# Kernel tuning notes

Hardware: AMD Instinct MI355X
Metric: run time of the kernel (lower is better)

The kernel has to match this reference:

```python
import math
import jax
import jax.numpy as jnp
from jax import lax

D_MODEL = 1024
BATCH = 4
SEQ = 8192
DEPTH = 4
DEC_BATCH = 16
DEC_SEQ = 64
PAST_LEN = 4096

CHUNK = 64
N_MIXERS = 4
Q_BLOCK = 128
NORM_EPS = 1e-6
ROPE_THETA = 10000.0
NEG_INF = -1e30
D_FF = 4 * D_MODEL

S5_GROUP = 16
S5_GROUPS = D_MODEL // S5_GROUP
S5_STATE = 64
S5_SCAN_BLOCK = 128
S5_DT_MIN = 1e-3
S5_DT_MAX = 1e-1

DIFF_HEADS = 8
DIFF_DH = D_MODEL // (2 * DIFF_HEADS)
DIFF_LAYER = 1
LAMBDA_INIT = 0.8 - 0.6 * math.exp(-0.3 * DIFF_LAYER)

MLA_HEADS = 16
MLA_Q_RANK = 256
MLA_KV_RANK = 128
MLA_NOPE = 64
MLA_ROPE = 32
MLA_V = 64
MLA_SCALE = (MLA_NOPE + MLA_ROPE) ** -0.5

SGU_CHUNK = 128
SGU_WIDTH = 2 * D_MODEL
SGU_GROUPS = 8
SGU_GDIM = SGU_WIDTH // SGU_GROUPS


def rmsnorm(x, g):
    xf = x.astype(jnp.float32)
    y = xf * lax.rsqrt(jnp.mean(xf * xf, axis=-1, keepdims=True) + NORM_EPS)
    return (y * g.astype(jnp.float32)).astype(x.dtype)


def modulate(x, g, shift, scale):
    return rmsnorm(x, g) * (1.0 + scale[:, None, :]) + shift[:, None, :]


def rope(x, pos):
    half = x.shape[-1] // 2
    inv_freq = ROPE_THETA ** (-jnp.arange(half, dtype=jnp.float32) / half)
    ang = pos.astype(jnp.float32)[:, None] * inv_freq[None, :]
    cos = jnp.cos(ang)[:, None, :]
    sin = jnp.sin(ang)[:, None, :]
    xf = x.astype(jnp.float32)
    x1, x2 = xf[..., :half], xf[..., half:]
    return jnp.concatenate([x1 * cos - x2 * sin, x1 * sin + x2 * cos], axis=-1).astype(x.dtype)


def block_causal_sweep(fn, q_parts, seq_len):
    nb = seq_len // Q_BLOCK
    key_chunk = jnp.arange(seq_len) // CHUNK

    def to_blocks(a):
        return jnp.moveaxis(a.reshape((a.shape[0], nb, Q_BLOCK) + a.shape[2:]), 1, 0)

    def body(args):
        j, qs = args
        q_chunk = (j * Q_BLOCK + jnp.arange(Q_BLOCK)) // CHUNK
        mask = key_chunk[None, :] <= q_chunk[:, None]
        return fn(qs, mask)

    out = lax.map(body, (jnp.arange(nb), tuple(to_blocks(a) for a in q_parts)))
    out = jnp.moveaxis(out, 0, 1)
    return out.reshape((out.shape[0], seq_len) + out.shape[3:])


def _lin_combine(e1, e2):
    a1, b1 = e1
    a2, b2 = e2
    return a1 * a2, a2 * b1 + b2


def s5_mixer(h, h0_re, h0_im, a_re, a_im, b_re, b_im, c_re, c_im, d, log_dt, w_glu_a, w_glu_b):
    B, L, _ = h.shape
    f32 = jnp.float32
    lam = lax.complex(a_re.astype(f32), a_im.astype(f32))
    dt = jnp.exp(log_dt.astype(f32))[:, None]
    a_bar = jnp.exp(lam * dt)
    b_bar = ((a_bar - 1.0) / lam)[..., None] * lax.complex(b_re.astype(f32), b_im.astype(f32))
    c_mat = lax.complex(c_re.astype(f32), c_im.astype(f32))
    u = h.astype(f32).reshape(B, L, S5_GROUPS, S5_GROUP)
    if h0_re is None:
        h0 = jnp.zeros((B, S5_GROUPS, S5_STATE), jnp.complex64)
    else:
        h0 = lax.complex(h0_re.astype(f32), h0_im.astype(f32))
    T = S5_SCAN_BLOCK if L % S5_SCAN_BLOCK == 0 else L
    ub = jnp.moveaxis(u.reshape(B, L // T, T, S5_GROUPS, S5_GROUP), 1, 0)

    def block(hc, u_blk):
        bu = jnp.einsum('gpc,btgc->btgp', b_bar, u_blk.astype(jnp.complex64))
        bu = bu.at[:, 0].add(a_bar * hc)
        a = jnp.broadcast_to(a_bar, bu.shape)
        _, hs = lax.associative_scan(_lin_combine, (a, bu), axis=1)
        y = jnp.real(jnp.einsum('gcp,btgp->btgc', c_mat, hs))
        return hs[:, -1], y

    h_last, ys = lax.scan(block, h0, ub)
    y = jnp.moveaxis(ys, 0, 1).reshape(B, L, D_MODEL) + d.astype(f32) * h.astype(f32)
    z = jax.nn.gelu(y).astype(h.dtype)
    out = (z @ w_glu_a) * jax.nn.sigmoid(z @ w_glu_b)
    return out, jnp.real(h_last).astype(h.dtype), jnp.imag(h_last).astype(h.dtype)


def diff_core(q, k, v, lam, mask):
    s = jnp.einsum('bqhcd,bkhcd->bhcqk', q, k, preferred_element_type=jnp.float32) * (DIFF_DH ** -0.5)
    if mask is not None:
        s = jnp.where(mask, s, NEG_INF)
    p = jax.nn.softmax(s, axis=-1)
    a = p[:, :, 0] - lam * p[:, :, 1]
    return jnp.einsum('bhqk,bkhe->bqhe', a, v).astype(v.dtype)


def diff_attn_mixer(h, pos, cache_k, cache_v, w_qkv, lq1, lk1, lq2, lk2, g_sub, w_o):
    B, L, _ = h.shape
    q, k, v = jnp.split(h @ w_qkv, 3, axis=-1)
    q = rope(q.reshape(B, L, 2 * DIFF_HEADS, DIFF_DH), pos).reshape(B, L, DIFF_HEADS, 2, DIFF_DH)
    k = rope(k.reshape(B, L, 2 * DIFF_HEADS, DIFF_DH), pos).reshape(B, L, DIFF_HEADS, 2, DIFF_DH)
    v = v.reshape(B, L, DIFF_HEADS, 2 * DIFF_DH)
    f32 = jnp.float32
    lam = (jnp.exp(jnp.sum(lq1.astype(f32) * lk1.astype(f32)))
           - jnp.exp(jnp.sum(lq2.astype(f32) * lk2.astype(f32))) + LAMBDA_INIT)
    if cache_k is None:
        o = block_causal_sweep(lambda qs, m: diff_core(qs[0], k, v, lam, m), (q,), L)
    else:
        P = cache_k.shape[1]
        k_all = jnp.concatenate([cache_k.reshape(B, P, DIFF_HEADS, 2, DIFF_DH), k], axis=1)
        v_all = jnp.concatenate([cache_v, v], axis=1)
        o = diff_core(q, k_all, v_all, lam, None)
    o = rmsnorm(o, g_sub) * (1.0 - LAMBDA_INIT)
    out = o.reshape(B, L, D_MODEL) @ w_o
    return out, k.reshape(B, L, DIFF_HEADS, 2 * DIFF_DH), v


def mla_core(q_nope, q_rope, k_nope, k_rope, v, mask):
    s = (jnp.einsum('bqhn,bkhn->bhqk', q_nope, k_nope, preferred_element_type=jnp.float32)
         + jnp.einsum('bqhe,bke->bhqk', q_rope, k_rope, preferred_element_type=jnp.float32)) * MLA_SCALE
    if mask is not None:
        s = jnp.where(mask, s, NEG_INF)
    p = jax.nn.softmax(s, axis=-1)
    return jnp.einsum('bhqk,bkhv->bqhv', p, v).astype(v.dtype)


def mla_mixer(h, pos, cache_ckv, cache_krope, w_dq, g_q, w_uq, w_dkv, g_kv, w_uk, w_uv, w_o):
    B, L, _ = h.shape
    q = (rmsnorm(h @ w_dq, g_q) @ w_uq).reshape(B, L, MLA_HEADS, MLA_NOPE + MLA_ROPE)
    q_nope = q[..., :MLA_NOPE]
    q_rope = rope(q[..., MLA_NOPE:], pos)
    kv = h @ w_dkv
    ckv = rmsnorm(kv[..., :MLA_KV_RANK], g_kv)
    krope = rope(kv[..., None, MLA_KV_RANK:], pos)[:, :, 0]
    if cache_ckv is None:
        ckv_all, krope_all = ckv, krope
    else:
        ckv_all = jnp.concatenate([cache_ckv, ckv], axis=1)
        krope_all = jnp.concatenate([cache_krope, krope], axis=1)
    k_nope = jnp.einsum('bkr,rhn->bkhn', ckv_all, w_uk)
    v = jnp.einsum('bkr,rhv->bkhv', ckv_all, w_uv)
    if cache_ckv is None:
        o = block_causal_sweep(lambda qs, m: mla_core(qs[0], qs[1], k_nope, krope_all, v, m),
                               (q_nope, q_rope), L)
    else:
        o = mla_core(q_nope, q_rope, k_nope, krope_all, v, None)
    out = o.reshape(B, L, MLA_HEADS * MLA_V) @ w_o
    return out, ckv, krope


def sgu_mixer(h, w_in, g_v, w_s, b_s, w_out):
    B, L, _ = h.shape
    u, v = jnp.split(jax.nn.gelu(h @ w_in), 2, axis=-1)
    v = rmsnorm(v, g_v)
    T = min(L, SGU_CHUNK)
    vb = v.reshape(B, L // T, T, SGU_GROUPS, SGU_GDIM)
    w = jnp.tril(w_s[:, :T, :T])
    sv = jnp.einsum('gts,bnsgd->bntgd', w, vb) + b_s[:, :T].T[:, :, None]
    out = (u * sv.reshape(B, L, SGU_WIDTH)) @ w_out
    return out, v


def sq_relu_mlp(h, w_up, w_down):
    return jnp.square(jax.nn.relu(h @ w_up)) @ w_down


def run_trunk(x, c, pos, past, p):
    new = {}
    cond = jax.nn.silu(c)
    for i in range(DEPTH):
        mod = cond @ p['w_ada'][i] + p['b_ada'][i]
        sh1, sc1, gt1, sh2, sc2, gt2 = jnp.split(mod, 6, axis=-1)
        h = modulate(x, p['g_mix'][i], sh1, sc1)
        kind = i % N_MIXERS
        if kind == 0:
            h0_re = None if past is None else past['s5_re']
            h0_im = None if past is None else past['s5_im']
            out, new['s5_re'], new['s5_im'] = s5_mixer(
                h, h0_re, h0_im, p['s5_a_re'], p['s5_a_im'], p['s5_b_re'], p['s5_b_im'],
                p['s5_c_re'], p['s5_c_im'], p['s5_d'], p['s5_log_dt'], p['s5_w_glu_a'], p['s5_w_glu_b'])
        elif kind == 1:
            ck = None if past is None else past['diff_k']
            cv = None if past is None else past['diff_v']
            out, new['diff_k'], new['diff_v'] = diff_attn_mixer(
                h, pos, ck, cv, p['diff_w_qkv'], p['diff_lambda_q1'], p['diff_lambda_k1'],
                p['diff_lambda_q2'], p['diff_lambda_k2'], p['diff_g_sub'], p['diff_w_o'])
        elif kind == 2:
            cc = None if past is None else past['mla_ckv']
            cr = None if past is None else past['mla_krope']
            out, new['mla_ckv'], new['mla_krope'] = mla_mixer(
                h, pos, cc, cr, p['mla_w_dq'], p['mla_g_q'], p['mla_w_uq'], p['mla_w_dkv'],
                p['mla_g_kv'], p['mla_w_uk'], p['mla_w_uv'], p['mla_w_o'])
        else:
            out, new['sgu_v'] = sgu_mixer(h, p['sgu_w_in'], p['sgu_g_v'], p['sgu_w_s'],
                                          p['sgu_b_s'], p['sgu_w_out'])
        x = x + (1.0 + gt1)[:, None, :] * out
        h = modulate(x, p['g_ffn'][i], sh2, sc2)
        x = x + (1.0 + gt2)[:, None, :] * sq_relu_mlp(h, p['w_up'][i], p['w_down'][i])
    return rmsnorm(x, p['g_final']), new


def setup_inputs(seed: int = 0) -> dict:
    key = jax.random.key(seed)
    keys = list(jax.random.split(key, 64))
    f32 = jnp.float32
    counter = [0]

    def nxt():
        k = keys[counter[0]]
        counter[0] += 1
        return k

    def nrm(shape, scale=1.0):
        return jax.random.normal(nxt(), shape, f32) * scale

# ... rest of the reference not shown
```

## Files before the change

### kernel.hip

```cpp
#include <hip/hip_runtime.h>
#include <hip/hip_cooperative_groups.h>
#include <stdint.h>
#include <stdio.h>
namespace cg = cooperative_groups;

#ifndef MK_SINGLE
#define MK_SINGLE 1
#endif

typedef unsigned short bf16_t;
typedef __attribute__((ext_vector_type(8))) short bf16x8;
typedef __attribute__((ext_vector_type(4))) short s16x4;
typedef __attribute__((ext_vector_type(4))) unsigned u32x4;
typedef __attribute__((ext_vector_type(16))) float f32x16;
typedef __bf16 bf2_t __attribute__((ext_vector_type(2)));
typedef float fl2_t __attribute__((ext_vector_type(2)));
#define DI __device__ __forceinline__
#define MFMA(a, b, c) __builtin_amdgcn_mfma_f32_32x32x16_bf16((a), (b), (c), 0, 0, 0)

constexpr int NTP = 32768, NTS = 1024, NT = 33792;
constexpr int SLK = 4160;
constexpr int KROWS = 99328;
constexpr float NORM_EPS = 1e-6f;
constexpr float LAMBDA_INIT = 0.35550906759096933f;
// ... 60 lines not shown
DI int pos_of(int row) { return row < NTP ? (row & 8191) : 4096 + ((row - NTP) & 63); }
DI int krow_of(int row) { return row < NTP ? row : NTP + ((row - NTP) >> 6) * SLK + 4096 + ((row - NTP) & 63); }
DI void rope_cs(int pos, float invf, float& c, float& s) {
  double t = (double)pos * (double)invf * 0.15915494309189535;
  t -= __builtin_rint(t);
  float ft = (float)t;
  c = __builtin_amdgcn_cosf(ft);
  s = __builtin_amdgcn_sinf(ft);
}
DI float wave_sum(float v) {
#pragma unroll
  for (int o = 32; o > 0; o >>= 1) v += __shfl_xor(v, o);
  return v;
}

constexpr int LST = 72;
template <class AF, class BF, class EPI>
DI void gemm_tile(bf16_t* smem, AF af, BF bf, int nkt, EPI epi) {
  const int tid = threadIdx.x, lane = tid & 63, wave = tid >> 6;
  const int wm = wave >> 1, wn = wave & 1, r = lane & 31, h = lane >> 5;
  bf16_t* sA = smem;
  bf16_t* sB = smem + 2 * 128 * LST;
  f32x16 acc[2][2];
#pragma unroll
  for (int a = 0; a < 2; ++a)
#pragma unroll
    for (int b = 0; b < 2; ++b)
#pragma unroll
      for (int i = 0; i < 16; ++i) acc[a][b][i] = 0.f;
  const int lr = tid >> 3, lc = (tid & 7) * 8;
  uint4 ra[4], rb[4];
#pragma unroll
  for (int i = 0; i < 4; ++i) {
    ra[i] = *(const uint4*)(af(lr + 32 * i, 0) + lc);
    rb[i] = *(const uint4*)(bf(lr + 32 * i, 0) + lc);
  }
#pragma unroll
  for (int i = 0; i < 4; ++i) {
    *(uint4*)(sA + (lr + 32 * i) * LST + lc) = ra[i];
    *(uint4*)(sB + (lr + 32 * i) * LST + lc) = rb[i];
  }
  __syncthreads();
  for (int kt = 0; kt < nkt; ++kt) {
    const bool more = (kt + 1 < nkt);
    if (more) {
#pragma unroll
      for (int i = 0; i < 4; ++i) {
        ra[i] = *(const uint4*)(af(lr + 32 * i, kt + 1) + lc);
        rb[i] = *(const uint4*)(bf(lr + 32 * i, kt + 1) + lc);
      }
    }
    const bf16_t* pa = sA + (kt & 1) * 128 * LST + (wm * 64 + r) * LST + h * 8;
    const bf16_t* pb = sB + (kt & 1) * 128 * LST + (wn * 64 + r) * LST + h * 8;
#pragma unroll
    for (int ks = 0; ks < 4; ++ks) {
      bf16x8 a0 = *(const bf16x8*)(pa + ks * 16);
      bf16x8 a1 = *(const bf16x8*)(pa + 32 * LST + ks * 16);
      bf16x8 b0 = *(const bf16x8*)(pb + ks * 16);
      bf16x8 b1 = *(const bf16x8*)(pb + 32 * LST + ks * 16);
      acc[0][0] = MFMA(a0, b0, acc[0][0]);
      acc[0][1] = MFMA(a0, b1, acc[0][1]);
      acc[1][0] = MFMA(a1, b0, acc[1][0]);
      acc[1][1] = MFMA(a1, b1, acc[1][1]);
    }
    if (more) {
      const int nb = ((kt + 1) & 1) * 128 * LST;
#pragma unroll
      for (int i = 0; i < 4; ++i) {
        *(uint4*)(sA + nb + (lr + 32 * i) * LST + lc) = ra[i];
        *(uint4*)(sB + nb + (lr + 32 * i) * LST + lc) = rb[i];
      }
    }
    __syncthreads();
  }
#pragma unroll
  for (int mi = 0; mi < 2; ++mi)
#pragma unroll
    for (int g = 0; g < 4; ++g) {
      float4 v0 = {acc[mi][0][4 * g], acc[mi][0][4 * g + 1], acc[mi][0][4 * g + 2], acc[mi][0][4 * g + 3]};
      float4 v1 = {acc[mi][1][4 * g], acc[mi][1][4 * g + 1], acc[mi][1][4 * g + 2], acc[mi][1][4 * g + 3]};
      epi(wm * 64 + mi * 32 + 8 * g + 4 * h, wn * 64 + r, v0, v1);
      __builtin_amdgcn_sched_barrier(0);
    }
}

DI float f4get(const float4& v, int j) { return j == 0 ? v.x : (j == 1 ? v.y : (j == 2 ? v.z : v.w)); }

template <class F>
DI void prep_w(bf16_t* dst, int K, int N, int ld, F colsrc) {
  const long total = (long)N * (K / 8);
  for (long idx = (long)blockIdx.x * 256 + threadIdx.x; idx < total; idx += (long)gridDim.x * 256) {
    const int n = (int)(idx % N);
    const int kg = (int)(idx / N);
    const float* s = colsrc(n);
    uint4 o = {0u, 0u, 0u, 0u};
    if (s) {
      s += (long)kg * 8 * ld;
      float v0 = s[0], v1 = s[(long)ld], v2 = s[2l * ld], v3 = s[3l * ld], v4 = s[4l * ld], v5 = s[5l * ld], v6 = s[6l * ld], v7 = s[7l * ld];
      o.x = pack2(v0, v1); o.y = pack2(v2, v3); o.z = pack2(v4, v5); o.w = pack2(v6, v7);
    }
    *(uint4*)(dst + (long)n * K + kg * 8) = o;
  }
}

DI void phase0(const P& p, float* smf) {
  unsigned char* ws = p.ws;
  const int gt = blockIdx.x * 256 + threadIdx.x, gs = gridDim.x * 256;
  {
    float* modp = (float*)(ws + W_MODP);
    for (int it = blockIdx.x; it < 768; it += gridDim.x) {
      const int kc = it / 96, ch = it % 96;
      __syncthreads();
      for (int e = threadIdx.x; e < 20 * 128; e += 256) {
        const int m = e >> 7, k = e & 127;
        const float c = (m < 4) ? p.in[2][m * 1024 + kc * 128 + k] : p.in[3][(m - 4) * 1024 + kc * 128 + k];
        smf[k * 20 + m] = c / (1.f + __expf(-c));
      }
      __syncthreads();
      const int n = ch * 256 + threadIdx.x;
      const int layer = n / 6144, col = n % 6144;
      const float* w = p.in[10] + ((long)(layer * 1024 + kc * 128)) * 6144 + col;
      float acc[20];
#pragma unroll
      for (int m = 0; m < 20; ++m) acc[m] = 0.f;
      for (int k = 0; k < 128; ++k) {
        const float wv = w[(long)k * 6144];
#pragma unroll
        for (int m = 0; m < 20; ++m) acc[m] += smf[k * 20 + m] * wv;
      }
#pragma unroll
      for (int m = 0; m < 20; ++m) modp[(long)(kc * 20 + m) * 24576 + n] = acc[m];
    }
  }
  {
    float2* ap = (float2*)(ws + W_AP);
    for (int idx = gt; idx < 64 * 65 * 64; idx += gs) {
      const int g = idx / (65 * 64), tau = (idx / 64) % 65, pp = idx & 63;
      const float dt = expf(p.in[24][g]);
      const float are = p.in[17][g * 64 + pp], aim = p.in[18][g * 64 + pp];
      const float mag = expf(are * dt * (float)tau);
      double t = (double)aim * (double)dt * (double)tau * 0.15915494309189535;
      t -= __builtin_rint(t);
      const float ft = (float)t;
      ap[idx] = make_float2(mag * __builtin_amdgcn_cosf(ft), mag * __builtin_amdgcn_sinf(ft));
    }
    float2* bb = (float2*)(ws + W_BBAR);
    for (int idx = gt; idx < 64 * 64 * 16; idx += gs) {
      const int g = idx / 1024, pp = (idx >> 4) & 63;
      const float dt = expf(p.in[24][g]);
      const float are = p.in[17][g * 64 + pp], aim = p.in[18][g * 64 + pp];
      const float mag = expf(are * dt);
      double t = (double)aim * (double)dt * 0.15915494309189535;
      t -= __builtin_rint(t);
      const float ft = (float)t;
      const float nr = mag * __builtin_amdgcn_cosf(ft) - 1.f, ni = mag * __builtin_amdgcn_sinf(ft);
      const float den = are * are + aim * aim;
      const float qr = (nr * are + ni * aim) / den, qi = (ni * are - nr * aim) / den;
      const float br = p.in[19][idx], bi = p.in[20][idx];
      bb[idx] = make_float2(qr * br - qi * bi, qr * bi + qi * br);
    }
  }
  if (gt == 0) {
    float s1 = 0.f, s2 = 0.f;
    for (int i = 0; i < 64; ++i) { s1 += p.in[28][i] * p.in[29][i]; s2 += p.in[30][i] * p.in[31][i]; }
    *(float*)(ws + W_LAM) = expf(s1) - expf(s2) + LAMBDA_INIT;
  }
// ... 168 lines not shown
        hr = nr; hi = ni;
      }
      p.out[O_S5RP + (bb * 64 + g) * 64 + pp] = hr;
      p.out[O_S5IP + (bb * 64 + g) * 64 + pp] = hi;
    } else {
      const int b = bb - 4;
      const long n = (long)g * 640 + 512 + b;
      float hr = p.in[4][(b * 64 + g) * 64 + pp], hi = p.in[5][(b * 64 + g) * 64 + pp];
      HG[n * 1152 + 1024 + pp] = f2bf(hr);
      HG[n * 1152 + 1088 + pp] = f2bf(hi);
      const float sr = sloc[n * 128 + pp], si = sloc[n * 128 + 64 + pp];
      p.out[O_S5RS + (b * 64 + g) * 64 + pp] = a.x * hr - a.y * hi + sr;
      p.out[O_S5IS + (b * 64 + g) * 64 + pp] = a.x * hi + a.y * hr + si;
    }
  }
}

DI const float* mod_ptr(const P& p, int layer, int k) { return (const float*)(p.ws + W_MOD) + layer * 6144 + k * 1024; }

DI void phase_s5a(const P& p, bf16_t* smem) {
  const bf16_t* HG = (const bf16_t*)(p.ws + W_BIG + B_HG);
  const bf16_t* ME = (const bf16_t*)(p.ws + W_MEND);
  float* sloc = (float*)(p.ws + W_BIG + B_SLOC);
  for (int t = blockIdx.x; t < 64 * 5; t += gridDim.x) {
    const int g = t / 5, mi = t % 5;
    const bf16_t* a0 = HG + (long)(g * 640 + mi * 128) * 1152;
    const bf16_t* b0 = ME + (long)g * 128 * 1024;
    float* o = sloc + (long)(g * 640 + mi * 128) * 128;
    gemm_tile(smem, [=](int r, int kt) { return a0 + (long)r * 1152 + kt * 64; }, [=](int r, int kt) { return b0 + (long)r * 1024 + kt * 64; }, 16,
              [=](int row0, int col, float4 v0, float4 v1) {
#pragma unroll
                for (int j = 0; j < 4; ++j) {
                  o[(long)(row0 + j) * 128 + col] = f4get(v0, j);
                  o[(long)(row0 + j) * 128 + col + 32] = f4get(v1, j);
                }
              });
  }
}

DI void phase_s5b(const P& p, bf16_t* smem) {
  const bf16_t* HG = (const bf16_t*)(p.ws + W_BIG + B_HG);
  const bf16_t* E = (const bf16_t*)(p.ws + W_E);
  const bf16_t* CH = (const bf16_t*)(p.ws + W_CH);
  bf16_t* Z = (bf16_t*)(p.ws + W_BIG + B_Z);
  for (int t = blockIdx.x; t < 64 * 5 * 8; t += gridDim.x) {
    const int g = t / 40, mi = (t % 40) >> 3, j = 7 - (t & 7);
    const int nE = 2 * j + 2;
    const bf16_t* a0 = HG + (long)(g * 640 + mi * 128) * 1152;
    const bf16_t* e0 = E + (long)g * 16 * 2048;
    const bf16_t* c0 = CH + ((long)g * 1024 + j * 128) * 128;
    gemm_tile(smem,
              [=](int r, int kt) { const int k = kt < nE ? kt : 16 + kt - nE; return a0 + (long)r * 1152 + k * 64; },
              [=](int r, int kt) -> const bf16_t* {
                if (kt < nE) { const int tt = 8 * j + (r >> 4), co = r & 15; return e0 + co * 2048 + (63 - tt) * 16 + kt * 64; }
                return c0 + (long)r * 128 + (kt - nE) * 64;
              },
              nE + 2,
              [=](int row0, int col, float4 v0, float4 v1) {
#pragma unroll
                for (int q = 0; q < 4; ++q) {
                  const int n = mi * 128 + row0 + q;
                  if (n < 528) {
                    const int c0_ = col, c1_ = col + 32;
                    const long tok0 = (long)n * 64 + 8 * j + (c0_ >> 4), tok1 = (long)n * 64 + 8 * j + (c1_ >> 4);
                    Z[tok0 * 1024 + g * 16 + (c0_ & 15)] = f2bf(gelu_t(f4get(v0, q)));
                    Z[tok1 * 1024 + g * 16 + (c1_ & 15)] = f2bf(gelu_t(f4get(v1, q)));
                  }
                }
              });
  }
}

template <class EPI>
DI void run_gemm(bf16_t* smem, const bf16_t* A, int lda, const bf16_t* B, int ldb, int mtiles, int ntiles, int nkt, EPI epi) {
  for (int t = blockIdx.x; t < mtiles * ntiles; t += gridDim.x) {
    const int mt = t / ntiles, nt = t % ntiles;
    const bf16_t* a0 = A + (long)mt * 128 * lda;
    const bf16_t* b0 = B + (long)nt * 128 * ldb;
    gemm_tile(smem, [=](int r, int kt) { return a0 + (long)r * lda + kt * 64; }, [=](int r, int kt) { return b0 + (long)r * ldb + kt * 64; }, nkt,
              [=](int row0, int col, float4 v0, float4 v1) { epi(mt * 128 + row0, nt * 128 + col, v0, v1); });
  }
}

DI void resid_add(const P& p, const float* gate, int row0, int col, float4 v0, float4 v1) {
  const float* gb = gate + (long)batch_of(row0) * 24576;
  const float g0 = 1.f + gb[col], g1 = 1.f + gb[col + 32];
#pragma unroll
  for (int j = 0; j < 4; ++j) {
    float* x = p.out + (long)(row0 + j) * 1024;
    x[col] += g0 * f4get(v0, j);
    x[col + 32] += g1 * f4get(v1, j);
  }
}

DI void phase_glu(const P& p, bf16_t* smem) {
  const float* gate = mod_ptr(p, 0, 2);
  run_gemm(smem, (const bf16_t*)(p.ws + W_BIG + B_Z), 1024, (const bf16_t*)(p.ws + W_GLU), 1024, 264, 16, 16,
           [=](int row0, int col, float4 v0, float4 v1) {
             const int oc = (col >> 6) * 32 + (col & 31);
             const float g0 = 1.f + gate[(long)batch_of(row0) * 24576 + oc];
#pragma unroll
             for (int j = 0; j < 4; ++j) {
               float* x = p.out + (long)(row0 + j) * 1024 + oc;
               *x += g0 * f4get(v0, j) * sigmoid_f(f4get(v1, j));
             }
           });
}

DI void phase_mlp_up(const P& p, bf16_t* smem, int layer) {
  bf16_t* act = (bf16_t*)(p.ws + W_BIG + B_ACT);
  run_gemm(smem, (const bf16_t*)(p.ws + W_H), 1024, (const bf16_t*)(p.ws + W_WUP) + (long)layer * 4096 * 1024, 1024, 264, 32, 16,
           [=](int row0, int col, float4 v0, float4 v1) {
#pragma unroll
             for (int j = 0; j < 4; ++j) {
               const float a = fmaxf(f4get(v0, j), 0.f), b = fmaxf(f4get(v1, j), 0.f);
               act[(long)(row0 + j) * 4096 + col] = f2bf(a * a);
               act[(long)(row0 + j) * 4096 + col + 32] = f2bf(b * b);
             }
           });
}

DI void phase_mlp_down(const P& p, bf16_t* smem, int layer) {
  const float* gate = mod_ptr(p, layer, 5);
  run_gemm(smem, (const bf16_t*)(p.ws + W_BIG + B_ACT), 4096, (const bf16_t*)(p.ws + W_WDN) + (long)layer * 1024 * 4096, 4096, 264, 8, 64,
           [=](int row0, int col, float4 v0, float4 v1) { resid_add(p, gate, row0, col, v0, v1); });
}

DI void phase_proj_resid(const P& p, bf16_t* smem, const bf16_t* A, int K, const bf16_t* B, int layer) {
  const float* gate = mod_ptr(p, layer, 2);
  run_gemm(smem, A, K, B, K, 264, 8, K / 64, [=](int row0, int col, float4 v0, float4 v1) { resid_add(p, gate, row0, col, v0, v1); });
}

DI void store_t4(bf16_t* dst, float4 v) { *(uint2*)dst = make_uint2(pack2(v.x, v.y), pack2(v.z, v.w)); }

DI void phase_qkv(const P& p, bf16_t* smem) {
  unsigned char* big = p.ws + W_BIG;
  bf16_t* Qb = (bf16_t*)(big + B_QB);
  bf16_t* Kb = (bf16_t*)(big + B_KB);
  bf16_t* VT = (bf16_t*)(big + B_VTD);
  const float qscale = 0.125f * L2E;
  run_gemm(smem, (const bf16_t*)(p.ws + W_H), 1024, (const bf16_t*)(p.ws + W_QKV), 1024, 264, 24, 16,
           [=](int row0, int col, float4 v0, float4 v1) {
             const int region = col >> 10;
             if (region < 2) {
               const int d = col & 31;
               const float invf = exp2f(-(float)d * (13.287712379549449f / 32.f));
#pragma unroll
               for (int j = 0; j < 4; ++j) {
                 const int row = row0 + j;
                 float c, s;
                 rope_cs(pos_of(row), invf, c, s);
                 const float x1 = f4get(v0, j), x2 = f4get(v1, j);
                 const float o1 = x1 * c - x2 * s, o2 = x1 * s + x2 * c;
                 if (region == 0) {
                   Qb[(long)row * 1024 + col] = f2bf(o1 * qscale);
                   Qb[(long)row * 1024 + col + 32] = f2bf(o2 * qscale);
                 } else {
                   const int kc = col - 1024;
                   float* ko = (row < NTP) ? p.out + O_DKP + (long)row * 1024 : p.out + O_DKS + (long)(row - NTP) * 1024;
                   ko[kc] = o1; ko[kc + 32] = o2;
                   const long kr = krow_of(row);
                   Kb[kr * 1024 + kc] = f2bf(o1);
                   Kb[kr * 1024 + kc + 32] = f2bf(o2);
                 }
               }
             } else {
               const int vc = col - 2048;
#pragma unroll
               for (int j = 0; j < 4; ++j) {
                 const int row = row0 + j;
                 float* vo = (row < NTP) ? p.out + O_DVP + (long)row * 1024 : p.out + O_DVS + (long)(row - NTP) * 1024;
                 vo[vc] = f4get(v0, j); vo[vc + 32] = f4get(v1, j);
               }
               long base; int Lk, key;
               if (row0 < NTP) { const int b = row0 >> 13; key = row0 & 8191; Lk = 8192; base = (long)b * 1024 * 8192; }
               else { const int b = (row0 - NTP) >> 6; key = 4096 + ((row0 - NTP) & 63); Lk = SLK; base = 4l * 1024 * 8192 + (long)b * 1024 * SLK; }
               store_t4(VT + base + (long)vc * Lk + key, v0);
               store_t4(VT + base + (long)(vc + 32) * Lk + key, v1);
             }
           });
  {
    const float* ck = p.in[6]; const float* cv = p.in[7];
    const long gt = (long)blockIdx.x * 256 + threadIdx.x, gs = (long)gridDim.x * 256;
    for (long idx = gt; idx < 16l * 4096 * 128; idx += gs) {
      const long rowc = idx >> 7; const int c8 = (int)(idx & 127) * 8;
      const int b = (int)(rowc >> 12), jk = (int)(rowc & 4095);
      const float4 a = *(const float4*)(ck + rowc * 1024 + c8), bq = *(const float4*)(ck + rowc * 1024 + c8 + 4);
      uint4 o = {pack2(a.x, a.y), pack2(a.z, a.w), pack2(bq.x, bq.y), pack2(bq.z, bq.w)};
      *(uint4*)(Kb + ((long)NTP + (long)b * SLK + jk) * 1024 + c8) = o;
    }
    for (long idx = gt; idx < 16l * 512 * 1024; idx += gs) {
      const int hd = (int)(idx & 1023); const long t = idx >> 10;
      const int kg = (int)(t & 511), b = (int)(t >> 9);
      const float* src = cv + ((long)b * 4096 + kg * 8) * 1024 + hd;
      const float v0 = src[0], v1 = src[1024], v2 = src[2048], v3 = src[3072], v4 = src[4096], v5 = src[5120], v6 = src[6144], v7 = src[7168];
      uint4 o = {pack2(v0, v1), pack2(v2, v3), pack2(v4, v5), pack2(v6, v7)};
      *(uint4*)(VT + 4l * 1024 * 8192 + (long)b * 1024 * SLK + (long)hd * SLK + kg * 8) = o;
    }
  }
}

DI void phase_mla_down(const P& p, bf16_t* smem) {
  unsigned char* big = p.ws + W_BIG;
  float* raw = (float*)(big + B_RAW);
  bf16_t* KR = (bf16_t*)(big + B_KR);
  run_gemm(smem, (const bf16_t*)(p.ws + W_H), 1024, (const bf16_t*)(p.ws + W_MD), 1024, 264, 4, 16,
           [=](int row0, int col, float4 v0, float4 v1) {
             if (col < 384) {
#pragma unroll
               for (int j = 0; j < 4; ++j) {
                 raw[(long)(row0 + j) * 384 + col] = f4get(v0, j);
                 raw[(long)(row0 + j) * 384 + col + 32] = f4get(v1, j);
               }
             } else if (col < 400) {
               const int i = col - 384;
               const float invf = exp2f(-(float)i * (13.287712379549449f / 16.f));
#pragma unroll
               for (int j = 0; j < 4; ++j) {
                 const int row = row0 + j;
                 float c, s;
                 rope_cs(pos_of(row), invf, c, s);
                 const float x1 = f4get(v0, j), x2 = f4get(v1, j);
                 const float o1 = x1 * c - x2 * s, o2 = x1 * s + x2 * c;
                 float* ko = (row < NTP) ? p.out + O_KRP + (long)row * 32 : p.out + O_KRS + (long)(row - NTP) * 32;
                 ko[i] = o1; ko[16 + i] = o2;
                 const long kr = krow_of(row);
                 KR[kr * 32 + i] = f2bf(o1); KR[kr * 32 + 16 + i] = f2bf(o2);
               }
             }
           });
  {
    bf16_t* CKV = (bf16_t*)(big + B_CKV);
    const float* cc = p.in[8]; const float* cr = p.in[9];
    const long gt = (long)blockIdx.x * 256 + threadIdx.x, gs = (long)gridDim.x * 256;
    for (long idx = gt; idx < 16l * 4096 * 16; idx += gs) {
      const long rowc = idx >> 4; const int c8 = (int)(idx & 15) * 8;
      const int b = (int)(rowc >> 12), jk = (int)(rowc & 4095);
      const float4 a = *(const float4*)(cc + rowc * 128 + c8), bq = *(const float4*)(cc + rowc * 128 + c8 + 4);
      uint4 o = {pack2(a.x, a.y), pack2(a.z, a.w), pack2(bq.x, bq.y), pack2(bq.z, bq.w)};
      *(uint4*)(CKV + ((long)NTP + (long)b * SLK + jk) * 128 + c8) = o;
    }
    for (long idx = gt; idx < 16l * 4096 * 4; idx += gs) {
      const long rowc = idx >> 2; const int c8 = (int)(idx & 3) * 8;
      const int b = (int)(rowc >> 12), jk = (int)(rowc & 4095);
      const float4 a = *(const float4*)(cr + rowc * 32 + c8), bq = *(const float4*)(cr + rowc * 32 + c8 + 4);
      uint4 o = {pack2(a.x, a.y), pack2(a.z, a.w), pack2(bq.x, bq.y), pack2(bq.z, bq.w)};
      *(uint4*)(KR + ((long)NTP + (long)b * SLK + jk) * 32 + c8) = o;
    }
  }
}

DI void phase_mla_norm(const P& p) {
  unsigned char* big = p.ws + W_BIG;
  const float* raw = (const float*)(big + B_RAW);
  bf16_t* CQ = (bf16_t*)(big + B_CQ);
  bf16_t* CKV = (bf16_t*)(big + B_CKV);
  const int lane = threadIdx.x & 63;
  const int wv = blockIdx.x * 4 + (threadIdx.x >> 6), nwv = gridDim.x * 4;
  const float4 gq = *(const float4*)(p.in[35] + lane * 4);
  const float2 gk = *(const float2*)(p.in[38] + lane * 2);
  for (int row = wv; row < NT; row += nwv) {
    const float4 q = *(const float4*)(raw + (long)row * 384 + lane * 4);
    const float2 k = *(const float2*)(raw + (long)row * 384 + 256 + lane * 2);
    const float sq = wave_sum(q.x * q.x + q.y * q.y + q.z * q.z + q.w * q.w);
    const float sk = wave_sum(k.x * k.x + k.y * k.y);
    const float rq = rsqrtf(sq * (1.f / 256.f) + NORM_EPS), rk = rsqrtf(sk * (1.f / 128.f) + NORM_EPS);
    *(uint2*)(CQ + (long)row * 256 + lane * 4) = make_uint2(pack2(q.x * rq * gq.x, q.y * rq * gq.y), pack2(q.z * rq * gq.z, q.w * rq * gq.w));
    const float c0 = k.x * rk * gk.x, c1 = k.y * rk * gk.y;
    float* co = (row < NTP) ? p.out + O_CKP + (long)row * 128 : p.out + O_CKS + (long)(row - NTP) * 128;
    *(float2*)(co + lane * 2) = make_float2(c0, c1);
    *(unsigned*)(CKV + (long)krow_of(row) * 128 + lane * 2) = pack2(c0, c1);
  }
}

DI void phase_mla_up(const P& p, bf16_t* smem) {
  unsigned char* big = p.ws + W_BIG;
  bf16_t* QM = (bf16_t*)(big + B_QM);
  bf16_t* KN = (bf16_t*)(big + B_KN);
  bf16_t* VT = (bf16_t*)(big + B_VTM);
  const float qscale = 0.10206207261596577f * L2E;
  run_gemm(smem, (const bf16_t*)(big + B_CQ), 256, (const bf16_t*)(p.ws + W_MUQ), 256, 264, 12, 4,
           [=](int row0, int col, float4 v0, float4 v1) {
             if (col < 1024) {
               const int o = (col >> 6) * 96 + (col & 63);
#pragma unroll
               for (int j = 0; j < 4; ++j) {
                 QM[(long)(row0 + j) * 1536 + o] = f2bf(f4get(v0, j) * qscale);
                 QM[(long)(row0 + j) * 1536 + o + 32] = f2bf(f4get(v1, j) * qscale);
               }
             } else {
               const int sp = (col - 1024) >> 6, ix = col & 31;
               const int head = sp * 2 + (ix >> 4), i = ix & 15;
               const float invf = exp2f(-(float)i * (13.287712379549449f / 16.f));
#pragma unroll
               for (int j = 0; j < 4; ++j) {
                 const int row = row0 + j;
                 float c, s;
                 rope_cs(pos_of(row), invf, c, s);
                 const float x1 = f4get(v0, j), x2 = f4get(v1, j);
                 QM[(long)row * 1536 + head * 96 + 64 + i] = f2bf((x1 * c - x2 * s) * qscale);
                 QM[(long)row * 1536 + head * 96 + 80 + i] = f2bf((x1 * s + x2 * c) * qscale);
               }
             }
           });
  run_gemm(smem, (const bf16_t*)(big + B_CKV), 128, (const bf16_t*)(p.ws + W_MUKV), 128, 776, 16, 2,
           [=](int row0, int col, float4 v0, float4 v1) {
             if (col < 1024) {
#pragma unroll
               for (int j = 0; j < 4; ++j) {
                 KN[(long)(row0 + j) * 1024 + col] = f2bf(f4get(v0, j));
                 KN[(long)(row0 + j) * 1024 + col + 32] = f2bf(f4get(v1, j));
               }
             } else {
               const int vc = col - 1024;
               long base; int Lk, key;
               if (row0 < NTP) { const int b = row0 >> 13; key = row0 & 8191; Lk = 8192; base = (long)b * 1024 * 8192; }
               else { const int b = (row0 - NTP) / SLK; key = (row0 - NTP) - b * SLK; Lk = SLK; base = 4l * 1024 * 8192 + (long)b * 1024 * SLK; }
               store_t4(VT + base + (long)vc * Lk + key, v0);
               store_t4(VT + base + (long)(vc + 32) * Lk + key, v1);
             }
           });
}

DI void phase_sgu_in(const P& p, bf16_t* smem) {
  unsigned char* big = p.ws + W_BIG;
  bf16_t* U = (bf16_t*)(big + B_U);
  bf16_t* VR = (bf16_t*)(big + B_VRAW);
  run_gemm(smem, (const bf16_t*)(p.ws + W_H), 1024, (const bf16_t*)(p.ws + W_SIN), 1024, 264, 32, 16,
           [=](int row0, int col, float4 v0, float4 v1) {
             bf16_t* dst = (col < 2048) ? U + col : VR + (col - 2048);
#pragma unroll
             for (int j = 0; j < 4; ++j) {
               dst[(long)(row0 + j) * 2048] = f2bf(gelu_t(f4get(v0, j)));
               dst[(long)(row0 + j) * 2048 + 32] = f2bf(gelu_t(f4get(v1, j)));
             }
           });
}

DI void phase_sgu_norm(const P& p, float* smf) {
  unsigned char* big = p.ws + W_BIG;
  const bf16_t* VR = (const bf16_t*)(big + B_VRAW);
  bf16_t* VTS = (bf16_t*)(big + B_VTS);
  const float* gv = p.in[43];
  const int lane = threadIdx.x & 63, wave = threadIdx.x >> 6;
  for (int c64 = blockIdx.x; c64 < 528; c64 += gridDim.x) {
    __syncthreads();
    for (int s = wave; s < 64; s += 4) {
      const bf16_t* rowp = VR + (long)(c64 * 64 + s) * 2048;
      float ss = 0.f;
#pragma unroll
      for (int i = 0; i < 4; ++i) {
        const uint4 q = *(const uint4*)(rowp + lane * 8 + 512 * i);
        const unsigned w[4] = {q.x, q.y, q.z, q.w};
#pragma unroll
        for (int e = 0; e < 4; ++e) {
          const float a = __uint_as_float(w[e] << 16), b = __uint_as_float(w[e] & 0xffff0000u);
          ss += a * a + b * b;
        }
      }
      ss = wave_sum(ss);
      if (lane == 0) smf[s] = rsqrtf(ss * (1.f / 2048.f) + NORM_EPS);
    }
    __syncthreads();
    for (int task = threadIdx.x; task < 512 * 8; task += 256) {
      const int d4 = (task & 511) * 4, sg = task >> 9;
      const float4 g4 = *(const float4*)(gv + d4);
      float v[8][4];
#pragma unroll
      for (int j = 0; j < 8; ++j) {
        const int s = sg * 8 + j;
        const uint2 q = *(const uint2*)(VR + (long)(c64 * 64 + s) * 2048 + d4);
        const float rs = smf[s];
        v[j][0] = __uint_as_float(q.x << 16) * rs * g4.x;
        v[j][1] = __uint_as_float(q.x & 0xffff0000u) * rs * g4.y;
        v[j][2] = __uint_as_float(q.y << 16) * rs * g4.z;
        v[j][3] = __uint_as_float(q.y & 0xffff0000u) * rs * g4.w;
        if (c64 >= 512) *(float4*)(p.out + O_SGV + (long)((c64 - 512) * 64 + s) * 2048 + d4) = make_float4(v[j][0], v[j][1], v[j][2], v[j][3]);
      }
#pragma unroll
      for (int e = 0; e < 4; ++e) {
        uint4 o = {pack2(v[0][e], v[1][e]), pack2(v[2][e], v[3][e]), pack2(v[4][e], v[5][e]), pack2(v[6][e], v[7][e])};
        *(uint4*)(VTS + ((long)c64 * 2048 + d4 + e) * 64 + sg * 8) = o;
      }
    }
  }
}

DI void phase_sgu_spatial(const P& p, bf16_t* smem) {
  unsigned char* big = p.ws + W_BIG;
  const bf16_t* U = (const bf16_t*)(big + B_U);
  const bf16_t* VTS = (const bf16_t*)(big + B_VTS);
  bf16_t* G = (bf16_t*)(big + B_G);
  const float* bs = p.in[45];
  for (int t = blockIdx.x; t < 264 * 16; t += gridDim.x) {
    const int mt = t >> 4, g = (t >> 1) & 7, dt = t & 1;
    const bf16_t* a0 = (const bf16_t*)(p.ws + (mt < 256 ? W_WS1 : W_WS2)) + g * 128 * 128;
    const bf16_t* b0 = VTS + ((long)mt * 2 * 2048 + g * 256 + dt * 128) * 64;
    const bool prompt = mt < 256;
    gemm_tile(smem, [=](int r, int kt) { return a0 + r * 128 + kt * 64; }, [=](int r, int kt) { return b0 + (long)kt * 2048 * 64 + r * 64; }, 2,
              [=](int row0, int col, float4 v0, float4 v1) {
                const int gc = g * 256 + dt * 128 + col;
#pragma unroll
                for (int j = 0; j < 4; ++j) {
                  const int tr = row0 + j;
                  const float bias = bs[g * 128 + (prompt ? tr : (tr & 63))];
                  const long o = (long)(mt * 128 + tr) * 2048 + gc;
                  G[o] = f2bf(bf2f(U[o]) * (f4get(v0, j) + bias));
                  G[o + 32] = f2bf(bf2f(U[o + 32]) * (f4get(v1, j) + bias));
                }
              });
  }
}
// ... 53 lines not shown
      const int i = it - 128; const int qc = 127 - (i >> 5); b = (i & 31) >> 3; hx = i & 7;
      qrow0 = b * 8192 + qc * 64; ntiles = qc + 1; Lk = 8192; R0 = (long)b * 8192; vbase = (long)b * 1024 * 8192;
    }
    bf16x8 qf[NKS];
    {
      const long qr = (long)(qrow0 + wq * 32 + r);
      const bf16_t* qp = MLA ? Q + qr * 1536 + (hx * 2 + wp) * 96 + 8 * hh : Q + qr * 1024 + (hx * 2 + wp) * 64 + 8 * hh;
#pragma unroll
      for (int ks = 0; ks < NKS; ++ks) qf[ks] = *(const bf16x8*)(qp + ks * 16);
    }
    f32x16 O[NDT];
#pragma unroll
    for (int d = 0; d < NDT; ++d)
#pragma unroll
      for (int i = 0; i < 16; ++i) O[d][i] = 0.f;
    float m_run = -1e30f, l_run = 0.f;
    u32x4 ld[NLD];
#define ATT_GLOAD(KT)                                                                                                   \
  {                                                                                                                     \
    const long kr0 = R0 + (long)(KT) * 64;                                                                              \
    _Pragma("unroll") for (int j = 0; j < 4; ++j) {                                                                     \
      const int c = j >> 1, id = tid + 256 * (j & 1), key = id >> 3, ch = id & 7;                                       \
      ld[j] = *(const u32x4*)(KK + (kr0 + key) * 1024 + (hx * 2 + c) * 64 + ch * 8);                                    \
    }                                                                                                                   \
    if (!MLA) {                                                                                                         \
      _Pragma("unroll") for (int i = 0; i < 4; ++i) {                                                                   \
        const int id = tid + 256 * i, dv = id >> 3, ch = id & 7;                                                        \
        ld[4 + i] = *(const u32x4*)(VT + vbase + (long)(hx * 128 + dv) * Lk + (KT) * 64 + ch * 8);                      \
      }                                                                                                                 \
    } else {                                                                                                            \
      _Pragma("unroll") for (int j = 0; j < 4; ++j) {                                                                   \
        const int c = j >> 1, id = tid + 256 * (j & 1), dv = id >> 3, ch = id & 7;                                      \
        ld[4 + j] = *(const u32x4*)(VT + vbase + (long)((hx * 2 + c) * 64 + dv) * Lk + (KT) * 64 + ch * 8);             \
      }                                                                                                                 \
      ld[NLD - 1] = *(const u32x4*)(KR + (kr0 + (tid >> 2)) * 32 + (tid & 3) * 8);                                      \
    }                                                                                                                   \
  }
#define ATT_SWRITE()                                                                                                    \
  {                                                                                                                     \
    _Pragma("unroll") for (int j = 0; j < 4; ++j) {                                                                     \
      const int c = j >> 1, id = tid + 256 * (j & 1), key = id >> 3, ch = id & 7;                                       \
      *(u32x4*)(smem + (c ? L_K1 : L_K0) + key * LST + ch * 8) = ld[j];                                                 \
    }                                                                                                                   \
    if (!MLA) {                                                                                                         \
      _Pragma("unroll") for (int i = 0; i < 4; ++i) {                                                                   \
        const int id = tid + 256 * i, dv = id >> 3, ch = id & 7;                                                        \
        *(u32x4*)(smem + L_V0 + dv * LST + ch * 8) = ld[4 + i];                                                         \
      }                                                                                                                 \
    } else {                                                                                                            \
      _Pragma("unroll") for (int j = 0; j < 4; ++j) {                                                                   \
        const int c = j >> 1, id = tid + 256 * (j & 1), dv = id >> 3, ch = id & 7;                                      \
        *(u32x4*)(smem + (c ? L_V1 : L_V0) + dv * LST + ch * 8) = ld[4 + j];                                            \
      }                                                                                                                 \
      *(u32x4*)(smem + L_KR + (tid >> 2) * 40 + (tid & 3) * 8) = ld[NLD - 1];                                           \
    }                                                                                                                   \
  }
    ATT_GLOAD(0)
    const bf16_t* sK = smem + (wp ? L_K1 : L_K0);
    const bf16_t* sV = smem + ((MLA && wp) ? L_V1 : L_V0);
    for (int kt = 0; kt < ntiles; ++kt) {
      __syncthreads();
      ATT_SWRITE()
      __syncthreads();
      if (kt + 1 < ntiles) ATT_GLOAD(kt + 1)
      f32x16 st[2];
#pragma unroll
      for (int mt = 0; mt < 2; ++mt) {
#pragma unroll
        for (int i = 0; i < 16; ++i) st[mt][i] = 0.f;
#pragma unroll
        for (int ks = 0; ks < NKS; ++ks) {
          bf16x8 a;
          if (ks < 4) a = *(const bf16x8*)(sK + (mt * 32 + r) * LST + ks * 16 + 8 * hh);
          else a = *(const bf16x8*)(smem + L_KR + (mt * 32 + r) * 40 + (ks - 4) * 16 + 8 * hh);
          st[mt] = MFMA(a, qf[ks], st[mt]);
        }
      }
      float mloc = st[0][0];
#pragma unroll
      for (int i = 1; i < 16; ++i) mloc = fmaxf(mloc, st[0][i]);
#pragma unroll
      for (int i = 0; i < 16; ++i) mloc = fmaxf(mloc, st[1][i]);
      mloc = fmaxf(mloc, __shfl_xor(mloc, 32));
      const float mnew = fmaxf(m_run, mloc);
      const float alpha = exp2f(m_run - mnew);
      m_run = mnew;
      float ps = 0.f;
#pragma unroll
      for (int mt = 0; mt < 2; ++mt)
#pragma unroll
        for (int i = 0; i < 16; ++i) { const float e = exp2f(st[mt][i] - mnew); st[mt][i] = e; ps += e; }
      l_run = l_run * alpha + ps;
#pragma unroll
      for (int d = 0; d < NDT; ++d)
#pragma unroll
        for (int i = 0; i < 16; ++i) O[d][i] *= alpha;
#pragma unroll
      for (int k2 = 0; k2 < 4; ++k2) {
        const bf16x8 pf = pack8(st[k2 >> 1], k2 & 1);
#pragma unroll
        for (int d = 0; d < NDT; ++d) {
          const bf16_t* vp = sV + (d * 32 + r) * LST + 16 * k2 + 4 * hh;
          const s16x4 lo = *(const s16x4*)vp;
          const s16x4 hi = *(const s16x4*)(vp + 8);
          const bf16x8 va = __builtin_shufflevector(lo, hi, 0, 1, 2, 3, 4, 5, 6, 7);
          O[d] = MFMA(va, pf, O[d]);
        }
      }
    }
    const float ltot = l_run + __shfl_xor(l_run, 32);
    const float linv = 1.f / ltot;
    const long orow = (long)(qrow0 + wq * 32 + r);
    if (MLA) {
#pragma unroll
      for (int d = 0; d < NDT; ++d)
#pragma unroll
        for (int g = 0; g < 4; ++g) {
          uint2 o = {pack2(O[d][4 * g] * linv, O[d][4 * g + 1] * linv), pack2(O[d][4 * g + 2] * linv, O[d][4 * g + 3] * linv)};
          *(uint2*)(OB + orow * 1024 + (hx * 2 + wp) * 64 + d * 32 + 8 * g + 4 * hh) = o;
        }
    } else {
      float* xs = (float*)smem;
      __syncthreads();
      if (wp == 1) {
#pragma unroll
        for (int d = 0; d < NDT; ++d)
#pragma unroll
          for (int i = 0; i < 16; ++i) xs[(wq * 64 + d * 16 + i) * 64 + lane] = O[d][i] * linv;
      }
      __syncthreads();
      if (wp == 0) {
        float ss = 0.f;
#pragma unroll
        for (int d = 0; d < NDT; ++d)
#pragma unroll
          for (int i = 0; i < 16; ++i) {
            const float o = O[d][i] * linv - lam * xs[(wq * 64 + d * 16 + i) * 64 + lane];
            O[d][i] = o; ss += o * o;
          }
        ss += __shfl_xor(ss, 32);
        const float rinv = rsqrtf(ss * (1.f / 128.f) + NORM_EPS) * (1.f - LAMBDA_INIT);
#pragma unroll
        for (int d = 0; d < NDT; ++d)
#pragma unroll
          for (int g = 0; g < 4; ++g) {
            const int dv = d * 32 + 8 * g + 4 * hh;
            const float4 gs4 = *(const float4*)(gsub + dv);
            uint2 o = {pack2(O[d][4 * g] * rinv * gs4.x, O[d][4 * g + 1] * rinv * gs4.y), pack2(O[d][4 * g + 2] * rinv * gs4.z, O[d][4 * g + 3] * rinv * gs4.w)};
            *(uint2*)(OB + orow * 1024 + hx * 128 + dv) = o;
          }
      }
    }
  }
}


#define XB_TMO      128
#define XB_XCNT(j)  (256  + 64 * (j))
#define XB_XSUB(j)  (1280 + 64 * (j))
#define XB_XGEN(j)  (2304 + 64 * (j))
#define XB_TOP      3328
#define XB_TOPGEN   3392
#define XCD_BAR_WORDS 3456
#define XB_SPIN_CAP (1u << 22)
#define LAS __attribute__((address_space(3)))
DI unsigned xb_ld(unsigned* p) { return __hip_atomic_load(p, __ATOMIC_RELAXED, __HIP_MEMORY_SCOPE_AGENT); }
DI unsigned xb_add(unsigned* p, unsigned v) { return __hip_atomic_fetch_add(p, v, __ATOMIC_RELAXED, __HIP_MEMORY_SCOPE_AGENT); }
DI unsigned xb_xcc_id() { return (unsigned)__builtin_amdgcn_s_getreg((3 << 11) | 20) & 0xFu; }
#define XB_SPIN(cond, bar) do { unsigned _sp = 0; while (cond) { __builtin_amdgcn_s_sleep(1); \
    if ((++_sp & 255u) == 0u) { if (xb_ld(&(bar)[XB_TMO])) break; if (_sp > XB_SPIN_CAP) { atomicAdd(&(bar)[XB_TMO], 1u); break; } } } } while (0)
struct XcdBarrier { unsigned* bar; unsigned x; volatile LAS unsigned* st; };
DI XcdBarrier xcd_barrier_post(unsigned* bar, volatile LAS unsigned* st) {
  XcdBarrier b; b.bar = bar; b.x = xb_xcc_id(); b.st = st;
  if (threadIdx.x == 0) (void)xb_add(&bar[XB_XCNT(b.x)], 1u);
  return b;
}
DI void xcd_barrier_complete(unsigned* bar, unsigned x, unsigned& nloc, unsigned& nx) {
  const unsigned G = gridDim.x * gridDim.y * gridDim.z;
  unsigned sum, cnt, mine, sp = 0u;
  for (;;) {
    sum = 0u; cnt = 0u; mine = 0u;
#pragma unroll
    for (unsigned j = 0; j < 16; ++j) { const unsigned c = xb_ld(&bar[XB_XCNT(j)]); sum += c; cnt += (c > 0u) ? 1u : 0u; mine = (j == x) ? c : mine; }
    if (sum == G) break;
    __builtin_amdgcn_s_sleep(1);
    if ((++sp & 255u) == 0u) { if (xb_ld(&bar[XB_TMO])) break; if (sp > XB_SPIN_CAP) { atomicAdd(&bar[XB_TMO], 1u); break; } }
  }
  nloc = mine > 0u ? mine : 1u; nx = cnt > 0u ? cnt : 1u;
// ... 127 lines not shown
```

Measured before the change: 10.70 ms.

## Use 256-row GEMM tiles with split-K tail, permuted V layout, lazy softmax rescale

Adds a 256x128 GEMM tile path and routes the GLU, MLP up/down, SGU input and residual projection GEMMs through it. The residual-add GEMMs split the leftover tail tiles along K and accumulate with atomics to fill the grid. The transposed V buffer is stored with a key permutation so the attention kernel can read one 8-wide vector instead of two 4-wide loads. The attention softmax now rescales only when the running max grows by more than 8 (in log2 units) and uses the raw exp2 intrinsic. Costs: a single-buffered LDS pipeline in the new tile, higher register pressure from twice the accumulators, atomic contention on the tail, and looser numerics from the deferred rescale.

```diff
diff --git a/kernel.hip b/kernel.hip
--- a/kernel.hip
+++ b/kernel.hip
@@ -166,6 +166,89 @@
       epi(wm * 64 + mi * 32 + 8 * g + 4 * h, wn * 64 + r, v0, v1);
       __builtin_amdgcn_sched_barrier(0);
     }
+}
+
+
+template <class AF, class BF, class EPI>
+DI void gemm_tile256(bf16_t* smem, AF af, BF bf, int nkt, EPI epi) {
+  const int tid = threadIdx.x, lane = tid & 63, wave = tid >> 6;
+  const int wm = wave >> 1, wn = wave & 1, r = lane & 31, h = lane >> 5;
+  bf16_t* sA = smem;
+  bf16_t* sB = smem + 256 * LST;
+  f32x16 acc[4][2];
+#pragma unroll
+  for (int a = 0; a < 4; ++a)
+#pragma unroll
+    for (int b = 0; b < 2; ++b)
+#pragma unroll
+      for (int i = 0; i < 16; ++i) acc[a][b][i] = 0.f;
+  const int lr = tid >> 3, lc = (tid & 7) * 8;
+  u32x4 rg[12];
+#pragma unroll
+  for (int i = 0; i < 8; ++i) rg[i] = *(const u32x4*)(af(lr + 32 * i, 0) + lc);
+#pragma unroll
+  for (int i = 0; i < 4; ++i) rg[8 + i] = *(const u32x4*)(bf(lr + 32 * i, 0) + lc);
+  for (int kt = 0; kt < nkt; ++kt) {
+    __syncthreads();
+#pragma unroll
+    for (int i = 0; i < 8; ++i) *(u32x4*)(sA + (lr + 32 * i) * LST + lc) = rg[i];
+#pragma unroll
+    for (int i = 0; i < 4; ++i) *(u32x4*)(sB + (lr + 32 * i) * LST + lc) = rg[8 + i];
+    __syncthreads();
+    if (kt + 1 < nkt) {
+#pragma unroll
+      for (int i = 0; i < 8; ++i) rg[i] = *(const u32x4*)(af(lr + 32 * i, kt + 1) + lc);
+#pragma unroll
+      for (int i = 0; i < 4; ++i) rg[8 + i] = *(const u32x4*)(bf(lr + 32 * i, kt + 1) + lc);
+    }
+    const bf16_t* pa = sA + (wm * 128 + r) * LST + h * 8;
+    const bf16_t* pb = sB + (wn * 64 + r) * LST + h * 8;
+#pragma unroll
+    for (int ks = 0; ks < 4; ++ks) {
+      const bf16x8 b0 = *(const bf16x8*)(pb + ks * 16);
+      const bf16x8 b1 = *(const bf16x8*)(pb + 32 * LST + ks * 16);
+#pragma unroll
+      for (int mi = 0; mi < 4; ++mi) {
+        const bf16x8 a = *(const bf16x8*)(pa + mi * 32 * LST + ks * 16);
+        acc[mi][0] = MFMA(a, b0, acc[mi][0]);
+        acc[mi][1] = MFMA(a, b1, acc[mi][1]);
+      }
+    }
+  }
+  __syncthreads();
+#pragma unroll
+  for (int mi = 0; mi < 4; ++mi)
+#pragma unroll
+    for (int g = 0; g < 4; ++g) {
+      float4 v0 = {acc[mi][0][4 * g], acc[mi][0][4 * g + 1], acc[mi][0][4 * g + 2], acc[mi][0][4 * g + 3]};
+      float4 v1 = {acc[mi][1][4 * g], acc[mi][1][4 * g + 1], acc[mi][1][4 * g + 2], acc[mi][1][4 * g + 3]};
+      epi(wm * 128 + mi * 32 + 8 * g + 4 * h, wn * 64 + r, v0, v1);
+      __builtin_amdgcn_sched_barrier(0);
+    }
+}
+
+template <bool SPLIT, class EPI>
+DI void run_gemm256(bf16_t* smem, const bf16_t* A, int lda, const bf16_t* B, int ldb, int mtiles, int ntiles, int nkt, EPI epi) {
+  const int T = mtiles * ntiles, G = gridDim.x;
+  int full = T, S = 1;
+  if (SPLIT) {
+    const int R = T % G;
+    if (R > 0) {
+      full = T - R;
+      S = 16;
+      while (S > 1 && (S * R > G || S > nkt)) S >>= 1;
+    }
+  }
+  const int items = full + (T - full) * S;
+  for (int it = blockIdx.x; it < items; it += G) {
+    int t = it, k0 = 0, nk = nkt; bool part = false;
+    if (it >= full) { const int j = it - full; t = full + j / S; nk = nkt / S; k0 = (j % S) * nk; part = (S > 1); }
+    const int mt = t / ntiles, nt = t % ntiles;
+    const bf16_t* a0 = A + (long)mt * 256 * lda + k0 * 64;
+    const bf16_t* b0 = B + (long)nt * 128 * ldb + k0 * 64;
+    gemm_tile256(smem, [=](int r, int kt) { return a0 + (long)r * lda + kt * 64; }, [=](int r, int kt) { return b0 + (long)r * ldb + kt * 64; }, nk,
+                 [=](int row0, int col, float4 v0, float4 v1) { epi(mt * 256 + row0, nt * 128 + col, v0, v1, part); });
+  }
 }
 
 DI float f4get(const float4& v, int j) { return j == 0 ? v.x : (j == 1 ? v.y : (j == 2 ? v.z : v.w)); }
@@ -500,21 +583,30 @@
   }
 }
 
-DI void resid_add(const P& p, const float* gate, int row0, int col, float4 v0, float4 v1) {
+DI void resid_add(const P& p, const float* gate, int row0, int col, float4 v0, float4 v1, bool part) {
   const float* gb = gate + (long)batch_of(row0) * 24576;
   const float g0 = 1.f + gb[col], g1 = 1.f + gb[col + 32];
-#pragma unroll
-  for (int j = 0; j < 4; ++j) {
-    float* x = p.out + (long)(row0 + j) * 1024;
-    x[col] += g0 * f4get(v0, j);
-    x[col + 32] += g1 * f4get(v1, j);
+  if (part) {
+#pragma unroll
+    for (int j = 0; j < 4; ++j) {
+      float* x = p.out + (long)(row0 + j) * 1024;
+      atomicAdd(x + col, g0 * f4get(v0, j));
+      atomicAdd(x + col + 32, g1 * f4get(v1, j));
+    }
+  } else {
+#pragma unroll
+    for (int j = 0; j < 4; ++j) {
+      float* x = p.out + (long)(row0 + j) * 1024;
+      x[col] += g0 * f4get(v0, j);
+      x[col + 32] += g1 * f4get(v1, j);
+    }
   }
 }
 
 DI void phase_glu(const P& p, bf16_t* smem) {
   const float* gate = mod_ptr(p, 0, 2);
-  run_gemm(smem, (const bf16_t*)(p.ws + W_BIG + B_Z), 1024, (const bf16_t*)(p.ws + W_GLU), 1024, 264, 16, 16,
-           [=](int row0, int col, float4 v0, float4 v1) {
+  run_gemm256<false>(smem, (const bf16_t*)(p.ws + W_BIG + B_Z), 1024, (const bf16_t*)(p.ws + W_GLU), 1024, 132, 16, 16,
+           [=](int row0, int col, float4 v0, float4 v1, bool) {
              const int oc = (col >> 6) * 32 + (col & 31);
              const float g0 = 1.f + gate[(long)batch_of(row0) * 24576 + oc];
 #pragma unroll
@@ -527,8 +619,8 @@
 
 DI void phase_mlp_up(const P& p, bf16_t* smem, int layer) {
   bf16_t* act = (bf16_t*)(p.ws + W_BIG + B_ACT);
-  run_gemm(smem, (const bf16_t*)(p.ws + W_H), 1024, (const bf16_t*)(p.ws + W_WUP) + (long)layer * 4096 * 1024, 1024, 264, 32, 16,
-           [=](int row0, int col, float4 v0, float4 v1) {
+  run_gemm256<false>(smem, (const bf16_t*)(p.ws + W_H), 1024, (const bf16_t*)(p.ws + W_WUP) + (long)layer * 4096 * 1024, 1024, 132, 32, 16,
+           [=](int row0, int col, float4 v0, float4 v1, bool) {
 #pragma unroll
              for (int j = 0; j < 4; ++j) {
                const float a = fmaxf(f4get(v0, j), 0.f), b = fmaxf(f4get(v1, j), 0.f);
@@ -540,15 +632,16 @@
 
 DI void phase_mlp_down(const P& p, bf16_t* smem, int layer) {
   const float* gate = mod_ptr(p, layer, 5);
-  run_gemm(smem, (const bf16_t*)(p.ws + W_BIG + B_ACT), 4096, (const bf16_t*)(p.ws + W_WDN) + (long)layer * 1024 * 4096, 4096, 264, 8, 64,
-           [=](int row0, int col, float4 v0, float4 v1) { resid_add(p, gate, row0, col, v0, v1); });
+  run_gemm256<true>(smem, (const bf16_t*)(p.ws + W_BIG + B_ACT), 4096, (const bf16_t*)(p.ws + W_WDN) + (long)layer * 1024 * 4096, 4096, 132, 8, 64,
+           [=](int row0, int col, float4 v0, float4 v1, bool part) { resid_add(p, gate, row0, col, v0, v1, part); });
 }
 
 DI void phase_proj_resid(const P& p, bf16_t* smem, const bf16_t* A, int K, const bf16_t* B, int layer) {
   const float* gate = mod_ptr(p, layer, 2);
-  run_gemm(smem, A, K, B, K, 264, 8, K / 64, [=](int row0, int col, float4 v0, float4 v1) { resid_add(p, gate, row0, col, v0, v1); });
-}
-
+  run_gemm256<true>(smem, A, K, B, K, 132, 8, K / 64, [=](int row0, int col, float4 v0, float4 v1, bool part) { resid_add(p, gate, row0, col, v0, v1, part); });
+}
+
+DI int vperm_key(int key) { const int q = (key >> 2) & 3; const int q2 = ((q & 1) << 1) | (q >> 1); return (key & ~15) | (q2 << 2); }
 DI void store_t4(bf16_t* dst, float4 v) { *(uint2*)dst = make_uint2(pack2(v.x, v.y), pack2(v.z, v.w)); }
 
 DI void phase_qkv(const P& p, bf16_t* smem) {
@@ -593,8 +686,8 @@
                long base; int Lk, key;
                if (row0 < NTP) { const int b = row0 >> 13; key = row0 & 8191; Lk = 8192; base = (long)b * 1024 * 8192; }
                else { const int b = (row0 - NTP) >> 6; key = 4096 + ((row0 - NTP) & 63); Lk = SLK; base = 4l * 1024 * 8192 + (long)b * 1024 * SLK; }
-               store_t4(VT + base + (long)vc * Lk + key, v0);
-               store_t4(VT + base + (long)(vc + 32) * Lk + key, v1);
+               store_t4(VT + base + (long)vc * Lk + vperm_key(key), v0);
+               store_t4(VT + base + (long)(vc + 32) * Lk + vperm_key(key), v1);
              }
            });
   {
@@ -612,8 +705,9 @@
       const int kg = (int)(t & 511), b = (int)(t >> 9);
       const float* src = cv + ((long)b * 4096 + kg * 8) * 1024 + hd;
       const float v0 = src[0], v1 = src[1024], v2 = src[2048], v3 = src[3072], v4 = src[4096], v5 = src[5120], v6 = src[6144], v7 = src[7168];
-      uint4 o = {pack2(v0, v1), pack2(v2, v3), pack2(v4, v5), pack2(v6, v7)};
-      *(uint4*)(VT + 4l * 1024 * 8192 + (long)b * 1024 * SLK + (long)hd * SLK + kg * 8) = o;
+      bf16_t* vd = VT + 4l * 1024 * 8192 + (long)b * 1024 * SLK + (long)hd * SLK;
+      *(uint2*)(vd + vperm_key(kg * 8)) = make_uint2(pack2(v0, v1), pack2(v2, v3));
+      *(uint2*)(vd + vperm_key(kg * 8 + 4)) = make_uint2(pack2(v4, v5), pack2(v6, v7));
     }
   }
 }
@@ -734,8 +828,8 @@
                long base; int Lk, key;
                if (row0 < NTP) { const int b = row0 >> 13; key = row0 & 8191; Lk = 8192; base = (long)b * 1024 * 8192; }
                else { const int b = (row0 - NTP) / SLK; key = (row0 - NTP) - b * SLK; Lk = SLK; base = 4l * 1024 * 8192 + (long)b * 1024 * SLK; }
-               store_t4(VT + base + (long)vc * Lk + key, v0);
-               store_t4(VT + base + (long)(vc + 32) * Lk + key, v1);
+               store_t4(VT + base + (long)vc * Lk + vperm_key(key), v0);
+               store_t4(VT + base + (long)(vc + 32) * Lk + vperm_key(key), v1);
              }
            });
 }
@@ -744,8 +838,8 @@
   unsigned char* big = p.ws + W_BIG;
   bf16_t* U = (bf16_t*)(big + B_U);
   bf16_t* VR = (bf16_t*)(big + B_VRAW);
-  run_gemm(smem, (const bf16_t*)(p.ws + W_H), 1024, (const bf16_t*)(p.ws + W_SIN), 1024, 264, 32, 16,
-           [=](int row0, int col, float4 v0, float4 v1) {
+  run_gemm256<false>(smem, (const bf16_t*)(p.ws + W_H), 1024, (const bf16_t*)(p.ws + W_SIN), 1024, 132, 32, 16,
+           [=](int row0, int col, float4 v0, float4 v1, bool) {
              bf16_t* dst = (col < 2048) ? U + col : VR + (col - 2048);
 #pragma unroll
              for (int j = 0; j < 4; ++j) {
@@ -965,28 +1059,29 @@
 #pragma unroll
       for (int i = 0; i < 16; ++i) mloc = fmaxf(mloc, st[1][i]);
       mloc = fmaxf(mloc, __shfl_xor(mloc, 32));
-      const float mnew = fmaxf(m_run, mloc);
-      const float alpha = exp2f(m_run - mnew);
-      m_run = mnew;
+      const bool need = mloc > m_run + 8.f;
+      if (__any(need)) {
+        const float mnew = need ? mloc : m_run;
+        const float alpha = __builtin_amdgcn_exp2f(m_run - mnew);
+        m_run = mnew;
+        l_run *= alpha;
+#pragma unroll
+        for (int d = 0; d < NDT; ++d)
+#pragma unroll
+          for (int i = 0; i < 16; ++i) O[d][i] *= alpha;
+      }
       float ps = 0.f;
 #pragma unroll
       for (int mt = 0; mt < 2; ++mt)
 #pragma unroll
-        for (int i = 0; i < 16; ++i) { const float e = exp2f(st[mt][i] - mnew); st[mt][i] = e; ps += e; }
-      l_run = l_run * alpha + ps;
-#pragma unroll
-      for (int d = 0; d < NDT; ++d)
-#pragma unroll
-        for (int i = 0; i < 16; ++i) O[d][i] *= alpha;
+        for (int i = 0; i < 16; ++i) { const float e = __builtin_amdgcn_exp2f(st[mt][i] - m_run); st[mt][i] = e; ps += e; }
+      l_run += ps;
 #pragma unroll
       for (int k2 = 0; k2 < 4; ++k2) {
         const bf16x8 pf = pack8(st[k2 >> 1], k2 & 1);
 #pragma unroll
         for (int d = 0; d < NDT; ++d) {
-          const bf16_t* vp = sV + (d * 32 + r) * LST + 16 * k2 + 4 * hh;
-          const s16x4 lo = *(const s16x4*)vp;
-          const s16x4 hi = *(const s16x4*)(vp + 8);
-          const bf16x8 va = __builtin_shufflevector(lo, hi, 0, 1, 2, 3, 4, 5, 6, 7);
+          const bf16x8 va = *(const bf16x8*)(sV + (d * 32 + r) * LST + 16 * k2 + 8 * hh);
           O[d] = MFMA(va, pf, O[d]);
         }
       }
```

Measured after the change: 9.494 ms. 11.3% less time.
